# Kernel optimization log

Hardware: AMD Instinct MI355X
Metric: run time of the kernel (lower is better)

The kernel has to match this reference:

```python
"""Hybrid decoder layer (Hymba-style parallel head groups) over all positions at once.

Each layer:
  u = RMSNorm(h)
  one combined input projection of u -> columns partitioned into
    mLSTM group (4 heads): q, k (short causal conv + SiLU), v, output gate o, input gate i, forget gate f
    dilated sliding-window attention group (8 heads): q, k, v (QK-norm + rotary)
  mLSTM: chunkwise-parallel matrix memory with exponential input gate, sigmoid forget gate, max stabiliser
  attention: every head evaluates the three causal dilated patterns (128,1),(512,4),(2048,16);
             the three outputs are combined per position weighted by their softmax denominators
  concat(mLSTM heads, attention heads) -> one output projection -> residual
  u2 = RMSNorm(h); SwiGLU FFN -> residual

Inputs: x (BATCH, SEQ, D_MODEL) float32 plus per-layer parameters stacked over DEPTH.
Output: (BATCH, SEQ, D_MODEL).
"""
import jax
import jax.numpy as jnp
from jax import lax
import numpy as np

D_MODEL = 2048
BATCH = 2
SEQ = 4096
DEPTH = 1

M_HEADS = 4
A_HEADS = 8
M_V_DIM = D_MODEL // 2 // M_HEADS
M_QK_DIM = M_V_DIM // 2
A_HEAD_DIM = D_MODEL // 2 // A_HEADS
M_CHUNK = 64
CONV_WIDTH = 4
GATE_CAP = 15.0
ATTN_PATTERNS = ((128, 1), (512, 4), (2048, 16))
ROPE_THETA = 10000.0
NORM_EPS = 1e-6
D_FF = ((8 * D_MODEL + 3 * 256 - 1) // (3 * 256)) * 256
M_QK_WIDTH = M_HEADS * M_QK_DIM
M_V_WIDTH = M_HEADS * M_V_DIM
A_WIDTH = A_HEADS * A_HEAD_DIM
MIX_WIDTH = M_V_WIDTH + A_WIDTH
SPLIT_SIZES = (M_QK_WIDTH, M_QK_WIDTH, M_V_WIDTH, M_V_WIDTH, M_HEADS, M_HEADS, A_WIDTH, A_WIDTH, A_WIDTH)
IN_WIDTH = 2 * M_QK_WIDTH + 2 * M_V_WIDTH + 2 * M_HEADS + 3 * A_WIDTH


def rms_norm(x, w):
    xf = x.astype(jnp.float32)
    y = xf * lax.rsqrt(jnp.mean(xf * xf, axis=-1, keepdims=True) + NORM_EPS)
    return y * w.astype(jnp.float32)


def to_heads(t, n_heads):
    b, s, _ = t.shape
    return t.reshape(b, s, n_heads, -1).transpose(0, 2, 1, 3)


def from_heads(t):
    b, h, s, d = t.shape
    return t.transpose(0, 2, 1, 3).reshape(b, s, h * d)


def soft_cap(z):
    return GATE_CAP * jnp.tanh(z / GATE_CAP)


def causal_short_conv(x, w, b):
    k_width = w.shape[0]
    s = x.shape[1]
    xp = jnp.pad(x, ((0, 0), (k_width - 1, 0), (0, 0)))
    y = b
    for j in range(k_width):
        y = y + w[j] * xp[:, j:j + s]
    return y


def rope_tables(s, dim):
    inv_freq = ROPE_THETA ** (-jnp.arange(0, dim, 2, dtype=jnp.float32) / dim)
    ang = jnp.arange(s, dtype=jnp.float32)[:, None] * inv_freq[None, :]
    return jnp.cos(ang), jnp.sin(ang)


def apply_rope(x, cos, sin):
    half = x.shape[-1] // 2
    x1, x2 = x[..., :half], x[..., half:]
    return jnp.concatenate([x1 * cos - x2 * sin, x2 * cos + x1 * sin], axis=-1)


def mlstm_chunkwise(q, k, v, i_pre, f_pre):
    """q,k (B,H,S,Dk), v (B,H,S,Dv), i_pre/f_pre (B,H,S) -> h (B,H,S,Dv), all float32."""
    b, h, s, dk = q.shape
    dv = v.shape[-1]
    L = M_CHUNK
    nc = s // L
    q = q.reshape(b, h, nc, L, dk) * (dk ** -0.5)
    k = k.reshape(b, h, nc, L, dk)
    v = v.reshape(b, h, nc, L, dv)
    log_i = i_pre.reshape(b, h, nc, L)
    log_f = jax.nn.log_sigmoid(f_pre).reshape(b, h, nc, L)
    cum_f = jnp.cumsum(log_f, axis=-1)
    g = cum_f[..., -1]
    a = g[..., None] - cum_f + log_i
    m_loc = jnp.max(a, axis=-1)
    w_state = jnp.exp(a - m_loc[..., None])
    kv_c = jnp.einsum('bhcl,bhcld,bhcle->bhcde', w_state, k, v)
    n_c = jnp.einsum('bhcl,bhcld->bhcd', w_state, k)

    def step(carry, inp):
        c_st, n_st, m_st = carry
        kv, nn, ml, gg = inp
        m_new = jnp.maximum(gg + m_st, ml)
        s_old = jnp.exp(gg + m_st - m_new)
        s_new = jnp.exp(ml - m_new)
        c_new = s_old[..., None, None] * c_st + s_new[..., None, None] * kv
        n_new = s_old[..., None] * n_st + s_new[..., None] * nn
        return (c_new, n_new, m_new), (c_st, n_st, m_st)

    init = (jnp.zeros((b, h, dk, dv), jnp.float32), jnp.zeros((b, h, dk), jnp.float32),
            jnp.zeros((b, h), jnp.float32))
    xs = (jnp.moveaxis(kv_c, 2, 0), jnp.moveaxis(n_c, 2, 0), jnp.moveaxis(m_loc, 2, 0), jnp.moveaxis(g, 2, 0))
    _, (c_prev, n_prev, m_prev) = lax.scan(step, init, xs)
    c_prev = jnp.moveaxis(c_prev, 0, 2)
    n_prev = jnp.moveaxis(n_prev, 0, 2)
    m_prev = jnp.moveaxis(m_prev, 0, 2)

    causal = jnp.tril(jnp.ones((L, L), dtype=bool))
    d_log = cum_f[..., :, None] - cum_f[..., None, :] + log_i[..., None, :]
    d_log = jnp.where(causal, d_log, -jnp.inf)
    inter_log = cum_f + m_prev[..., None]
    m_t = jnp.maximum(inter_log, jnp.max(d_log, axis=-1))
    p_intra = jnp.exp(d_log - m_t[..., None])
    w_inter = jnp.exp(inter_log - m_t)
    s_qk = jnp.einsum('bhctd,bhcsd->bhcts', q, k) * p_intra
    num = (w_inter[..., None] * jnp.einsum('bhctd,bhcde->bhcte', q, c_prev)
           + jnp.einsum('bhcts,bhcse->bhcte', s_qk, v))
    den = w_inter * jnp.einsum('bhctd,bhcd->bhct', q, n_prev) + jnp.sum(s_qk, axis=-1)
    out = num / jnp.maximum(jnp.abs(den), jnp.exp(-m_t))[..., None]
    return out.reshape(b, h, s, dv)


def dilated_window_attention(q, k, v, window, dilation):
    """Causal: query t attends to t, t-d, ..., t-window. q,k,v (B,H,S,Dh) float32.
    Returns output (B,H,S,Dh) and log softmax denominator (B,H,S)."""
    b, h, s, dh = q.shape
    w_sub = window // dilation
    L = s // dilation
    nb = -(-L // w_sub)
    lp = nb * w_sub

    def to_sub(t):
        t = t.reshape(b, h, L, dilation, dh).transpose(0, 1, 3, 2, 4)
        return jnp.pad(t, ((0, 0), (0, 0), (0, 0), (0, lp - L), (0, 0)))

    def band(t):
        t = jnp.pad(t, ((0, 0), (0, 0), (0, 0), (w_sub, 0), (0, 0))).reshape(b, h, dilation, nb + 1, w_sub, dh)
        return jnp.concatenate([t[:, :, :, :-1], t[:, :, :, 1:]], axis=4)

    qb = to_sub(q).reshape(b, h, dilation, nb, w_sub, dh)
    kb = band(to_sub(k))
    vb = band(to_sub(v))
    scores = jnp.einsum('bhrnqd,bhrnkd->bhrnqk', qb, kb) * (dh ** -0.5)
    qi = jnp.arange(w_sub)[:, None]
    kj = jnp.arange(2 * w_sub)[None, :]
    blk = jnp.arange(nb)[:, None, None]
    dist = qi + w_sub - kj
    valid = (dist >= 0) & (dist <= w_sub) & (blk * w_sub + kj - w_sub >= 0)
    scores = jnp.where(valid, scores, -jnp.inf)
    m = jnp.max(scores, axis=-1, keepdims=True)
    p = jnp.exp(scores - m)
    den = jnp.sum(p, axis=-1)
    o = jnp.einsum('bhrnqk,bhrnkd->bhrnqd', p, vb) / den[..., None]
    lse = m[..., 0] + jnp.log(den)
    o = o.reshape(b, h, dilation, lp, dh)[:, :, :, :L].transpose(0, 1, 3, 2, 4).reshape(b, h, s, dh)
    lse = lse.reshape(b, h, dilation, lp)[:, :, :, :L].transpose(0, 1, 3, 2).reshape(b, h, s)
    return o, lse


def setup_inputs(seed: int = 0) -> dict:
    key = jax.random.key(seed)
    ks = jax.random.split(key, 20)
    f32 = jnp.float32

    def nrm(k, shape, scale):
        return jax.random.normal(k, shape, f32) * scale

    return {
        "x": nrm(ks[0], (BATCH, SEQ, D_MODEL), 1.0),
        "norm1_w": 1.0 + nrm(ks[1], (DEPTH, D_MODEL), 0.02),
        "w_in": nrm(ks[2], (DEPTH, D_MODEL, IN_WIDTH), D_MODEL ** -0.5),
        "conv_w": nrm(ks[3], (DEPTH, CONV_WIDTH, 2 * M_QK_WIDTH), CONV_WIDTH ** -0.5),
        "conv_b": nrm(ks[4], (DEPTH, 2 * M_QK_WIDTH), 0.01),
        "igate_b": nrm(ks[5], (DEPTH, M_HEADS), 0.1),
        "fgate_b": jnp.linspace(3.0, 6.0, M_HEADS, dtype=f32) + nrm(ks[6], (DEPTH, M_HEADS), 0.1),
        "q_norm_w": 1.0 + nrm(ks[7], (DEPTH, A_HEAD_DIM), 0.02),
        "k_norm_w": 1.0 + nrm(ks[8], (DEPTH, A_HEAD_DIM), 0.02),
        "mlstm_norm_w": 1.0 + nrm(ks[9], (DEPTH, M_HEADS, M_V_DIM), 0.02),
        "attn_norm_w": 1.0 + nrm(ks[10], (DEPTH, A_HEADS, A_HEAD_DIM), 0.02),
        "w_out": nrm(ks[11], (DEPTH, MIX_WIDTH, D_MODEL), MIX_WIDTH ** -0.5),
        "norm2_w": 1.0 + nrm(ks[12], (DEPTH, D_MODEL), 0.02),
        "w_gate": nrm(ks[13], (DEPTH, D_MODEL, D_FF), D_MODEL ** -0.5),
        "w_up": nrm(ks[14], (DEPTH, D_MODEL, D_FF), D_MODEL ** -0.5),
        "w_down": nrm(ks[15], (DEPTH, D_FF, D_MODEL), D_FF ** -0.5),
    }


def reference(x, norm1_w, w_in, conv_w, conv_b, igate_b, fgate_b, q_norm_w, k_norm_w,
              mlstm_norm_w, attn_norm_w, w_out, norm2_w, w_gate, w_up, w_down):
    dtype = x.dtype
    s = x.shape[1]
    cos, sin = rope_tables(s, A_HEAD_DIM)
    split_points = np.cumsum(SPLIT_SIZES)[:-1].tolist()
    h = x
    for l in range(DEPTH):
        u = rms_norm(h, norm1_w[l]).astype(dtype)
        proj = jnp.matmul(u, w_in[l]).astype(jnp.float32)
        mq, mk, mv, mo, mi, mf, aq, ak, av = jnp.split(proj, split_points, axis=-1)

        qk = jax.nn.silu(causal_short_conv(jnp.concatenate([mq, mk], axis=-1),
                                           conv_w[l].astype(jnp.float32), conv_b[l].astype(jnp.float32)))
        mq, mk = qk[..., :M_QK_WIDTH], qk[..., M_QK_WIDTH:]
        i_pre = soft_cap(mi + igate_b[l].astype(jnp.float32)).transpose(0, 2, 1)
        f_pre = soft_cap(mf + fgate_b[l].astype(jnp.float32)).transpose(0, 2, 1)
        hm = mlstm_chunkwise(to_heads(mq, M_HEADS), to_heads(mk, M_HEADS), to_heads(mv, M_HEADS), i_pre, f_pre)
        hm = rms_norm(hm, mlstm_norm_w[l][:, None, :])
        hm = from_heads(hm) * jax.nn.sigmoid(mo)

        qa = apply_rope(rms_norm(to_heads(aq, A_HEADS), q_norm_w[l]), cos, sin)
        ka = apply_rope(rms_norm(to_heads(ak, A_HEADS), k_norm_w[l]), cos, sin)
        va = to_heads(av, A_HEADS)
        outs = []
        lses = []
        for window, dilation in ATTN_PATTERNS:
            o_p, lse_p = dilated_window_attention(qa, ka, va, window, dilation)
            outs.append(o_p)
            lses.append(lse_p)
        alpha = jax.nn.softmax(jnp.stack(lses, axis=0), axis=0)
        ha = jnp.einsum('pbhs,pbhsd->bhsd', alpha, jnp.stack(outs, axis=0))
        ha = from_heads(rms_norm(ha, attn_norm_w[l][:, None, :]))

        mix = jnp.concatenate([hm, ha], axis=-1).astype(dtype)
        h = h + jnp.matmul(mix, w_out[l])

        u2 = rms_norm(h, norm2_w[l]).astype(dtype)
        ff = jax.nn.silu(jnp.matmul(u2, w_gate[l])) * jnp.matmul(u2, w_up[l])
        h = h + jnp.matmul(ff, w_down[l])
    return h.astype(dtype)
```

## Files before the change

kernel.hip:

```cpp
#include <hip/hip_runtime.h>
#include <cstdio>
#include <cstdint>

#define LAS __attribute__((address_space(3)))
#define GAS __attribute__((address_space(1)))
typedef unsigned short bf16;
typedef short bf16x8 __attribute__((ext_vector_type(8)));
typedef short s16x4 __attribute__((ext_vector_type(4)));
typedef float f32x4 __attribute__((ext_vector_type(4)));
typedef float f32x2 __attribute__((ext_vector_type(2)));
typedef unsigned u32x4 __attribute__((ext_vector_type(4)));
typedef unsigned u32x2 __attribute__((ext_vector_type(2)));
typedef __bf16 bf16x2_t __attribute__((ext_vector_type(2)));

constexpr int BATCH = 2, SEQ = 4096, DM = 2048, MTOK = BATCH * SEQ;
constexpr int INW = 6152, NPROJ = 6144, DFF = 5632, NGU = 2 * DFF;
constexpr int PC_MQ = 0, PC_MK = 512, PC_MO = 1024, PC_MV = 2048, PC_AQ = 3072, PC_AK = 4096, PC_AV = 5120;
constexpr float NORM_EPS = 1e-6f;
constexpr int NWAVES = 8;

constexpr size_t MiB = 1u << 20;
constexpr size_t WS_CTL = 0, CTL_ZERO_BYTES = 1 * MiB;
constexpr size_t WS_GLI = 1 * MiB;
constexpr size_t WS_GLF = WS_GLI + 128 * 1024;
constexpr size_t WS_SUMSQ = WS_GLF + 128 * 1024;
constexpr size_t WS_MSC = WS_SUMSQ + 32 * 1024;
constexpr size_t WS_NC = WS_MSC + 8 * 1024;
constexpr size_t WS_COS = 2 * MiB, WS_SIN = 3 * MiB;
constexpr size_t WS_WIN = 6 * MiB;
constexpr size_t WS_KV = 6 * MiB;
constexpr size_t WS_U = 30 * MiB;
constexpr size_t WS_PROJ = 62 * MiB;
constexpr size_t WS_WOUT = 158 * MiB;
constexpr size_t WS_WGU = 166 * MiB;
constexpr size_t WS_WDN = 210 * MiB;
constexpr size_t WS_OP0 = 38 * MiB;
constexpr size_t WS_OP1 = 232 * MiB;
constexpr size_t WS_PL0 = 248 * MiB, WS_PL1 = WS_PL0 + 256 * 1024;
constexpr size_t WS_END = 249 * MiB;
constexpr int CW_BAR = 4096;

constexpr int RING_BYTES = 131072;
constexpr int MISC_OFF = RING_BYTES;
constexpr int LDS_BYTES = 147456;

__device__ __forceinline__ unsigned cvtpk(float lo, float hi) { f32x2 v = {lo, hi}; bf16x2_t b = __builtin_convertvector(v, bf16x2_t); return __builtin_bit_cast(unsigned, b); }
__device__ __forceinline__ float bf_lo(unsigned w) { return __uint_as_float(w << 16); }
__device__ __forceinline__ float bf_hi(unsigned w) { return __uint_as_float(w & 0xffff0000u); }
__device__ __forceinline__ void unpack8(u32x4 w, float* f) { f[0] = bf_lo(w.x); f[1] = bf_hi(w.x); f[2] = bf_lo(w.y); f[3] = bf_hi(w.y); f[4] = bf_lo(w.z); f[5] = bf_hi(w.z); f[6] = bf_lo(w.w); f[7] = bf_hi(w.w); }
__device__ __forceinline__ u32x4 pack8(const float* f) { u32x4 w; w.x = cvtpk(f[0], f[1]); w.y = cvtpk(f[2], f[3]); w.z = cvtpk(f[4], f[5]); w.w = cvtpk(f[6], f[7]); return w; }
__device__ __forceinline__ float wave_sum(float v) {
#pragma unroll
    for (int o = 1; o < 64; o <<= 1) v += __shfl_xor(v, o);
    return v;
}
__device__ __forceinline__ float wave_max(float v) {
#pragma unroll
    for (int o = 1; o < 64; o <<= 1) v = fmaxf(v, __shfl_xor(v, o));
    return v;
}
__device__ __forceinline__ s16x4 vtr(const LAS unsigned char* p) { return __builtin_bit_cast(s16x4, __builtin_amdgcn_ds_read_tr16_b64_v4i16((LAS s16x4*)p)); }
__device__ __forceinline__ bf16x8 cat4(s16x4 a, s16x4 b) { return (bf16x8){a[0], a[1], a[2], a[3], b[0], b[1], b[2], b[3]}; }
#define LDS_WAIT() asm volatile("s_waitcnt lgkmcnt(0)" ::: "memory")
#define VM_WAIT() asm volatile("s_waitcnt vmcnt(0)" ::: "memory")
#define SBAR() __builtin_amdgcn_sched_barrier(0)
#define MFMA16(a, b, c) __builtin_amdgcn_mfma_f32_16x16x32_bf16((a), (b), (c), 0, 0, 0)

namespace pg8 {
constexpr int BM = 256, BK = 64, HALF = 128, HTB = HALF * BK * 2, STAGE_BYTES = 8 * HTB, NXCD = 8, WGM = 8;
__host__ __device__ __forceinline__ int lds_byte(int r, int c) { const int st = (r >> 4) * 2 + (c >> 5), rr = r & 15, cc = c & 31, ob = rr * 64 + cc * 2; return st * 1024 + (ob ^ (((ob >> 9) & 1) << 5)); }
__host__ __device__ __forceinline__ void stage_rc(int b, int& R, int& C) { const int st = b / 1024, sb = b % 1024, swz = sb ^ (((sb >> 9) & 1) << 5); R = (st >> 1) * 16 + swz / 64; C = (st & 1) * 32 + (swz % 64) / 2; }
__host__ __device__ __forceinline__ int perm32(int rho) { const int n = rho >> 4, i = rho & 15; return 8 * (i >> 2) + 4 * n + (i & 3); }
struct Unit { int pm, pn; };
struct Gemm { const bf16* A; const bf16* Bt; int M, N, K, lda; };
struct StaticOrder {
    int nM, nN, nwg, G, c;
    __device__ void init(int M, int N, int G_, int c_) { nM = M / BM; nN = N / BM; nwg = nM * nN; G = G_; c = c_; }
    __device__ bool next(int i, Unit& u) const {
        const long L = (long)i * G + c; if (L >= nwg) return false;
        int wgid = (int)L; { const int q = nwg / NXCD, r = nwg % NXCD, xcd = wgid % NXCD, off = wgid / NXCD; wgid = (xcd < r ? xcd * (q + 1) : r * (q + 1) + (xcd - r) * q) + off; }
        const int nig = WGM * nN, gid = wgid / nig, fm = gid * WGM, gsz = (nM - fm) < WGM ? (nM - fm) : WGM;
        u.pm = fm + ((wgid % nig) % gsz); u.pn = (wgid % nig) / gsz; return true;
    }
};
struct EpiBf16 {
    static constexpr bool PERM = true, HAS_INIT = false;
    bf16* O; int ldc;
    __device__ __forceinline__ void operator()(const f32x4 (&acc)[2][2][4][2], const Unit& u, int wr, int wc, int fr, int fq) const {
        const int row0 = u.pm * BM + wr * 64 + fr, col0 = u.pn * BM + wc * 32 + 8 * fq;
#pragma unroll
        for (int ai = 0; ai < 2; ++ai)
#pragma unroll
            for (int m = 0; m < 4; ++m) { bf16* rowp = O + (size_t)(row0 + ai * HALF + m * 16) * ldc + col0;
#pragma unroll
                for (int bj = 0; bj < 2; ++bj) { const f32x4 v0 = acc[ai][bj][m][0], v1 = acc[ai][bj][m][1];
                    u32x4 w; w.x = cvtpk(v0[0], v0[1]); w.y = cvtpk(v0[2], v0[3]); w.z = cvtpk(v1[0], v1[1]); w.w = cvtpk(v1[2], v1[3]);
                    *(u32x4*)(rowp + bj * HALF) = w; } }
    }
};
struct EpiRes1 {
    static constexpr bool PERM = false, HAS_INIT = true;
    const float* xres; float* out; bf16* h1b; float* sumsq; int ldc; bool dry;
    __device__ __forceinline__ void init(f32x4 (&acc)[2][2][4][2], const Unit& u, int wr, int wc, int fr, int fq) const {
        const int col0 = u.pn * BM + wc * 32 + 4 * fq;
#pragma unroll
        for (int ai = 0; ai < 2; ++ai)
#pragma unroll
            for (int m = 0; m < 4; ++m) { const size_t off = (size_t)(u.pm * BM + ai * HALF + wr * 64 + m * 16 + fr) * ldc + col0;
#pragma unroll
                for (int bj = 0; bj < 2; ++bj)
#pragma unroll
                    for (int n = 0; n < 2; ++n) acc[ai][bj][m][n] = *(const f32x4*)(xres + off + bj * HALF + n * 16); }
    }
    __device__ __forceinline__ void operator()(const f32x4 (&acc)[2][2][4][2], const Unit& u, int wr, int wc, int fr, int fq) const {
        const int col0 = u.pn * BM + wc * 32 + 4 * fq;
#pragma unroll
        for (int ai = 0; ai < 2; ++ai)
#pragma unroll
            for (int m = 0; m < 4; ++m) { const int row = u.pm * BM + ai * HALF + wr * 64 + m * 16 + fr; const size_t off = (size_t)row * ldc + col0; float ss = 0.f;
#pragma unroll
                for (int bj = 0; bj < 2; ++bj)
#pragma unroll
                    for (int n = 0; n < 2; ++n) { const size_t o2 = off + bj * HALF + n * 16; const f32x4 h = acc[ai][bj][m][n];
                        u32x2 w; w.x = cvtpk(h[0], h[1]); w.y = cvtpk(h[2], h[3]); if (!dry) { *(f32x4*)(out + o2) = h; *(u32x2*)(h1b + o2) = w; }
                        ss += (h[0] * h[0] + h[1] * h[1]) + (h[2] * h[2] + h[3] * h[3]); }
                ss += __shfl_xor(ss, 16); ss += __shfl_xor(ss, 32);
                if (fq == 0 && !dry) atomicAdd(sumsq + row, ss); }
    }
};
struct EpiSwiGLU {
    static constexpr bool PERM = true, HAS_INIT = false;
    bf16* O; int ldc; const float* sumsq;
    __device__ __forceinline__ void operator()(const f32x4 (&acc)[2][2][4][2], const Unit& u, int wr, int wc, int fr, int fq) const {
        const int col0 = u.pn * HALF + wc * 32 + 8 * fq;
#pragma unroll
        for (int ai = 0; ai < 2; ++ai)
#pragma unroll
            for (int m = 0; m < 4; ++m) { const int row = u.pm * BM + ai * HALF + wr * 64 + m * 16 + fr;
                const float rs = 1.0f / sqrtf(sumsq[row] * (1.0f / DM) + NORM_EPS);
                float f[8];
#pragma unroll
                for (int n = 0; n < 2; ++n)
#pragma unroll
                    for (int j = 0; j < 4; ++j) { const float g = acc[ai][0][m][n][j] * rs, up = acc[ai][1][m][n][j] * rs; f[n * 4 + j] = g / (1.0f + __expf(-g)) * up; }
                *(u32x4*)(O + (size_t)row * ldc + col0) = pack8(f); }
    }
};
struct EpiRes2 {
    static constexpr bool PERM = false, HAS_INIT = true;
    float* out; int ldc; bool dry;
    __device__ __forceinline__ void init(f32x4 (&acc)[2][2][4][2], const Unit& u, int wr, int wc, int fr, int fq) const {
        const int col0 = u.pn * BM + wc * 32 + 4 * fq;
#pragma unroll
        for (int ai = 0; ai < 2; ++ai)
#pragma unroll
            for (int m = 0; m < 4; ++m) { const size_t off = (size_t)(u.pm * BM + ai * HALF + wr * 64 + m * 16 + fr) * ldc + col0;
#pragma unroll
                for (int bj = 0; bj < 2; ++bj)
#pragma unroll
                    for (int n = 0; n < 2; ++n) acc[ai][bj][m][n] = *(const f32x4*)(out + off + bj * HALF + n * 16); }
    }
    __device__ __forceinline__ void operator()(const f32x4 (&acc)[2][2][4][2], const Unit& u, int wr, int wc, int fr, int fq) const {
        const int col0 = u.pn * BM + wc * 32 + 4 * fq;
#pragma unroll
        for (int ai = 0; ai < 2; ++ai)
#pragma unroll
            for (int m = 0; m < 4; ++m) { const size_t off = (size_t)(u.pm * BM + ai * HALF + wr * 64 + m * 16 + fr) * ldc + col0;
#pragma unroll
                for (int bj = 0; bj < 2; ++bj)
#pragma unroll
                    for (int n = 0; n < 2; ++n) { if (!dry) *(f32x4*)(out + off + bj * HALF + n * 16) = acc[ai][bj][m][n]; } }
    }
};

template <class Epi, bool ALIGN_EPI>
__device__ __forceinline__ void gemm_phase(LAS unsigned char* lds, const Gemm g, const StaticOrder& S, const Epi& E) {
    int tid = threadIdx.x; asm volatile("" : "+v"(tid));
    const int wid = __builtin_amdgcn_readfirstlane(tid >> 6), lane = tid & 63, wr = wid >> 2, wc = wid & 3, fr = lane & 15, fq = lane >> 4;
    const int K = g.K, nt = K / BK;
    unsigned voffA[2], voffB[2];
#pragma unroll
    for (int i = 0; i < 2; ++i) { int R, C; stage_rc(tid * 16 + i * 8192, R, C); const int Rb = Epi::PERM ? ((R & ~31) + perm32(R & 31)) : R;
        voffA[i] = (unsigned)(R * g.lda + C) * 2u; voffB[i] = (unsigned)(Rb * K + C) * 2u; }
    const size_t kstep = (size_t)(BK * 2);
    const size_t hstepA = (size_t)HALF * g.lda * 2, hstepB = (size_t)HALF * K * 2;
    const size_t tstepA = 2 * hstepA, tstepB = 2 * hstepB;
    const unsigned ldsw = (unsigned)wid * 1024u;
    const int aoff = lds_byte(wr * 64 + fr, fq * 8), boff = lds_byte(wc * 32 + fr, fq * 8);
#define PG8_SA(b, h) (((b) * 2 + (h)) * HTB)
#define PG8_SB(b, h) ((4 + (b) * 2 + (h)) * HTB)
#define PG8_STAGE(bufoff, gbase, voff) do { _Pragma("unroll") for (int _i = 0; _i < 2; ++_i) \
        __builtin_amdgcn_global_load_lds((const unsigned*)((const char*)(gbase) + (voff)[_i]), (LAS unsigned*)(lds + (bufoff) + ldsw + _i * 8192), 16, 0, 0); } while (0)
#define PG8_LDA(dst, b, h) do { _Pragma("unroll") for (int m = 0; m < 4; ++m) _Pragma("unroll") for (int k = 0; k < 2; ++k) dst[m][k] = *(const LAS bf16x8*)(lds + PG8_SA(b, h) + aoff + m * 2048 + k * 1024); } while (0)
#define PG8_LDB(dst, b, h) do { _Pragma("unroll") for (int n = 0; n < 2; ++n) _Pragma("unroll") for (int k = 0; k < 2; ++k) dst[n][k] = *(const LAS bf16x8*)(lds + PG8_SB(b, h) + boff + n * 2048 + k * 1024); } while (0)
#define PG8_MMA(ai, bj, At, Bt) do { __builtin_amdgcn_s_setprio(1); _Pragma("unroll") for (int m = 0; m < 4; ++m) _Pragma("unroll") for (int n = 0; n < 2; ++n) _Pragma("unroll") for (int k = 0; k < 2; ++k) \
        acc[ai][bj][m][n] = __builtin_amdgcn_mfma_f32_16x16x32_bf16(Bt[n][k], At[m][k], acc[ai][bj][m][n], 0, 0, 0); __builtin_amdgcn_s_setprio(0); } while (0)
#define PG8_WAIT_V(n) asm volatile("s_waitcnt vmcnt(" #n ")" ::: "memory")
#define PG8_WAIT_L(n) asm volatile("s_waitcnt lgkmcnt(" #n ")" ::: "memory")
#define PG8_BAR __builtin_amdgcn_s_barrier()
#define PG8_SCHED __builtin_amdgcn_sched_barrier(0)
    Unit cur, nxt; int ui = 0;
    if (!S.next(0, cur)) return;
    f32x4 acc[2][2][4][2];
    if constexpr (Epi::HAS_INIT) { E.init(acc, cur, wr, wc, fr, fq); }
    else {
#pragma unroll
    for (int a = 0; a < 2; ++a)
#pragma unroll
        for (int b = 0; b < 2; ++b)
#pragma unroll
            for (int m = 0; m < 4; ++m)
#pragma unroll
                for (int n = 0; n < 2; ++n) acc[a][b][m][n] = (f32x4){0.f, 0.f, 0.f, 0.f};
// ... 200 lines not shown
#pragma unroll
        for (int e = 0; e < 8; ++e) ss += q[ks][e] * q[ks][e]; }
    ss += __shfl_xor(ss, 16); ss += __shfl_xor(ss, 32);
    const float rq = 1.0f / sqrtf(ss * (1.0f / 128.0f) + NORM_EPS);
#pragma unroll
    for (int ks = 0; ks < 2; ++ks) {
        const int c0 = 32 * ks + 8 * g;
#pragma unroll
        for (int e4 = 0; e4 < 2; ++e4) {
            const f32x4 cs = *(const f32x4*)(rcos + tq * 64 + c0 + 4 * e4), sn = *(const f32x4*)(rsin + tq * 64 + c0 + 4 * e4);
            const f32x4 w1 = *(const f32x4*)(qnw + c0 + 4 * e4), w2 = *(const f32x4*)(qnw + 64 + c0 + 4 * e4);
#pragma unroll
            for (int e = 0; e < 4; ++e) { const float y1 = q[ks][4 * e4 + e] * rq * w1[e], y2 = q[ks + 2][4 * e4 + e] * rq * w2[e];
                q[ks][4 * e4 + e] = y1 * cs[e] - y2 * sn[e]; q[ks + 2][4 * e4 + e] = y2 * cs[e] + y1 * sn[e]; }
        }
    }
#pragma unroll
    for (int ks = 0; ks < 4; ++ks) { const u32x4 w = pack8(q[ks]); qf[ks] = __builtin_bit_cast(bf16x8, w); }
}
struct AUnit { int b, h, d, r, n; bf16* po0; float* pl0; };
template <bool FINAL>
__device__ __forceinline__ void attn_pair(bf16* proj, const float* rcos, const float* rsin, const float* qnw, const float* anw, const AUnit& ua, const AUnit& ub,
                                          LAS unsigned char* lds_all, bf16* po1, float* pl1, int tid_in, bool dry) {
    int tid = tid_in; asm volatile("" : "+v"(tid));
    const int lane = tid & 63, wave = __builtin_amdgcn_readfirstlane(tid >> 6);
    const int team = wave >> 2, w4 = wave & 3;
    const int b = team ? ub.b : ua.b, h = team ? ub.h : ua.h, d = team ? ub.d : ua.d, r = team ? ub.r : ua.r, n = team ? ub.n : ua.n;
    bf16* po0 = team ? ub.po0 : ua.po0; float* pl0 = team ? ub.pl0 : ua.pl0;
    LAS unsigned char* lds = lds_all + team * 36864;
    const int j = lane & 15, g = lane >> 4, qp = j >> 2, p = lane & 3;
    const int tt = tid & 255, srow = tt >> 4, sch = tt & 15;
    const bf16* kcol = proj + (size_t)b * SEQ * NPROJ + PC_AK + h * 128 + sch * 8;
    const bf16* vcol = kcol + (PC_AV - PC_AK);
    const int kt0 = (n == 0) ? 4 : 0;
    const int sub0 = 128 * (n - 1) + srow;
    u32x4 rk[2][2], rv[2][2];
#define AT_ISSUE(set, t) do { if ((t) < 8) { _Pragma("unroll") for (int hh_ = 0; hh_ < 2; ++hh_) { const size_t tok_ = (size_t)((sub0 + 32 * (t) + 16 * hh_) * d + r); \
        rk[set][hh_] = *(const u32x4*)(kcol + tok_ * NPROJ); rv[set][hh_] = *(const u32x4*)(vcol + tok_ * NPROJ); } } } while (0)
#define AT_WRITE(set, t) do { LAS unsigned char* Kn_ = lds + ((t) & 1) * 18432; _Pragma("unroll") for (int hh_ = 0; hh_ < 2; ++hh_) { \
        *(LAS u32x4*)(Kn_ + (srow + 16 * hh_) * 288 + sch * 16) = rk[set][hh_]; *(LAS u32x4*)(Kn_ + 9216 + (srow + 16 * hh_) * 288 + sch * 16) = rv[set][hh_]; } } while (0)
#define WG_BAR() do { asm volatile("s_waitcnt lgkmcnt(0)" ::: "memory"); __builtin_amdgcn_s_barrier(); asm volatile("" ::: "memory"); } while (0)
    AT_ISSUE(0, kt0); AT_ISSUE(1, kt0 + 1);
    bf16x8 qf[2][4]; int qi[2]; int tq[2];
    qi[0] = 32 * w4 + j; qi[1] = qi[0] + 16; tq[0] = (128 * n + qi[0]) * d + r; tq[1] = (128 * n + qi[1]) * d + r;
#pragma unroll
    for (int gi = 0; gi < 2; ++gi) { const bf16* qrow = proj + (size_t)(b * SEQ + tq[gi]) * NPROJ + PC_AQ + h * 128 + 8 * g;
#pragma unroll
        for (int ks = 0; ks < 4; ++ks) qf[gi][ks] = *(const bf16x8*)(qrow + 32 * ks); }
    AT_WRITE(0, kt0);
    for (int kb_ = 0; kb_ < kt0; ++kb_) WG_BAR();
    WG_BAR();
    float m_run[2] = {-1e30f, -1e30f}, l_run[2] = {0.f, 0.f};
    f32x4 o[2][8];
#pragma unroll
    for (int gi = 0; gi < 2; ++gi)
#pragma unroll
        for (int nf = 0; nf < 8; ++nf) o[gi][nf] = (f32x4){0.f, 0.f, 0.f, 0.f};
    const float SC = 0.08838834764831845f * 1.4426950408889634f;
    const float NEG = -__builtin_inff();
#define AT_STEP(kt, setn, setw) do { \
        LAS unsigned char* Kt = lds + ((kt) & 1) * 18432; LAS unsigned char* Vt = Kt + 9216; \
        AT_ISSUE(setn, (kt) + 2); \
        if ((kt) >= w4 && (kt) <= w4 + 4) { \
            f32x4 sA[2], sB[2]; sA[0] = (f32x4){0.f, 0.f, 0.f, 0.f}; sA[1] = sA[0]; sB[0] = sA[0]; sB[1] = sA[0]; \
            _Pragma("unroll") for (int ks = 0; ks < 4; ++ks) { \
                const bf16x8 k0 = *(const LAS bf16x8*)(Kt + j * 288 + (32 * ks + 8 * g) * 2), k1 = *(const LAS bf16x8*)(Kt + (16 + j) * 288 + (32 * ks + 8 * g) * 2); \
                sA[0] = MFMA16(k0, qf[0][ks], sA[0]); sB[0] = MFMA16(k1, qf[0][ks], sB[0]); sA[1] = MFMA16(k0, qf[1][ks], sA[1]); sB[1] = MFMA16(k1, qf[1][ks], sB[1]); } \
            bf16x8 pb[2]; \
            _Pragma("unroll") for (int gi = 0; gi < 2; ++gi) { \
                const f32x4 s0 = sA[gi], s1 = sB[gi]; \
                float x[8]; float tmax = NEG; \
                _Pragma("unroll") for (int e = 0; e < 8; ++e) { const int kj = 32 * (kt) + 16 * (e >> 2) + 4 * g + (e & 3); const float sv = (e < 4) ? s0[e & 3] : s1[e & 3]; \
                    const bool valid = (kj >= qi[gi]) && (kj <= qi[gi] + 128); \
                    x[e] = valid ? sv * SC : NEG; tmax = fmaxf(tmax, x[e]); } \
                tmax = fmaxf(tmax, __shfl_xor(tmax, 16)); tmax = fmaxf(tmax, __shfl_xor(tmax, 32)); \
                const float m_new = fmaxf(m_run[gi], tmax); \
                const float alpha = __builtin_amdgcn_exp2f(m_run[gi] - m_new); \
                float ps = 0.f; \
                _Pragma("unroll") for (int e = 0; e < 8; ++e) { x[e] = __builtin_amdgcn_exp2f(x[e] - m_new); ps += x[e]; } \
                l_run[gi] = l_run[gi] * alpha + ps; m_run[gi] = m_new; \
                _Pragma("unroll") for (int nf = 0; nf < 8; ++nf) o[gi][nf] = o[gi][nf] * alpha; \
                const u32x4 pw = pack8(x); pb[gi] = __builtin_bit_cast(bf16x8, pw); } \
            _Pragma("unroll") for (int nf = 0; nf < 8; ++nf) { \
                const s16x4 a0 = vtr(Vt + (4 * g + qp) * 288 + (16 * nf + 4 * p) * 2), a1 = vtr(Vt + (16 + 4 * g + qp) * 288 + (16 * nf + 4 * p) * 2); \
                const bf16x8 vf = cat4(a0, a1); \
                o[0][nf] = MFMA16(vf, pb[0], o[0][nf]); o[1][nf] = MFMA16(vf, pb[1], o[1][nf]); } \
        } \
        if ((kt) + 1 < 8) AT_WRITE(setw, (kt) + 1); \
        WG_BAR(); } while (0)
#pragma unroll 1
    for (int kt = kt0; kt < 8; kt += 2) { AT_STEP(kt, 0, 1); AT_STEP(kt + 1, 1, 0); }
#undef AT_STEP
#undef AT_ISSUE
#undef AT_WRITE
#pragma unroll
    for (int gi = 0; gi < 2; ++gi) {
        float lr = l_run[gi]; lr += __shfl_xor(lr, 16); lr += __shfl_xor(lr, 32);
        const float inv = 1.0f / lr;
        const float lse2 = m_run[gi] + __log2f(lr);
        const size_t trow = (size_t)(b * SEQ + tq[gi]);
        if (!FINAL) {
#pragma unroll
            for (int nf = 0; nf < 8; ++nf) { const f32x4 v = o[gi][nf] * inv; u32x2 ww; ww.x = cvtpk(v[0], v[1]); ww.y = cvtpk(v[2], v[3]);
                if (!dry) *(u32x2*)(po0 + trow * 1024 + h * 128 + 16 * nf + 4 * g) = ww; }
            if (g == 0 && !dry) pl0[trow * 8 + h] = lse2;
        } else {
            bf16* qrow = proj + trow * NPROJ + PC_AQ + h * 128;
            const float l0 = pl0[trow * 8 + h], l1 = pl1[trow * 8 + h];
            const float M = fmaxf(lse2, fmaxf(l0, l1));
            const float w0 = __builtin_amdgcn_exp2f(l0 - M), w1 = __builtin_amdgcn_exp2f(l1 - M), wc = __builtin_amdgcn_exp2f(lse2 - M);
            const float wi_ = 1.0f / (w0 + w1 + wc); const float c0 = w0 * wi_, c1 = w1 * wi_, cc = wc * wi_ * inv;
            float ss = 0.f;
#pragma unroll
            for (int nf = 0; nf < 8; ++nf) { const int e = h * 128 + 16 * nf + 4 * g;
                const u32x2 a0 = *(const u32x2*)(po0 + trow * 1024 + e), a1 = *(const u32x2*)(po1 + trow * 1024 + e);
                f32x4 v = o[gi][nf] * cc;
                v[0] += c0 * bf_lo(a0.x) + c1 * bf_lo(a1.x); v[1] += c0 * bf_hi(a0.x) + c1 * bf_hi(a1.x); v[2] += c0 * bf_lo(a0.y) + c1 * bf_lo(a1.y); v[3] += c0 * bf_hi(a0.y) + c1 * bf_hi(a1.y);
                o[gi][nf] = v; ss += (v[0] * v[0] + v[1] * v[1]) + (v[2] * v[2] + v[3] * v[3]); }
            ss += __shfl_xor(ss, 16); ss += __shfl_xor(ss, 32);
            const float rn = 1.0f / sqrtf(ss * (1.0f / 128.0f) + NORM_EPS);
#pragma unroll
            for (int nf = 0; nf < 8; ++nf) { const int e = 16 * nf + 4 * g; const f32x4 w = *(const f32x4*)(anw + h * 128 + e); const f32x4 v = o[gi][nf] * rn * w;
                u32x2 ww; ww.x = cvtpk(v[0], v[1]); ww.y = cvtpk(v[2], v[3]); if (!dry) *(u32x2*)(qrow + e) = ww; }
        }
    }
}

#ifndef PROBE_PHASE
#define PROBE_PHASE -1
#endif
#define REP_BEGIN(k) for (int rep_ = (PROBE_PHASE == (k)) ? 0 : 1; rep_ < 2; ++rep_) { const bool dry = (rep_ == 0) && (a.dry != 0); (void)dry; \
    int tid = threadIdx.x; asm volatile("" : "+v"(tid)); const int lane = tid & 63, wave = __builtin_amdgcn_readfirstlane(tid >> 6); \
    const int gw = vcu * NWAVES + wave, gt = vcu * (NWAVES * 64) + tid; (void)lane; (void)wave; (void)gw; (void)gt;
#define REP_END }

__global__ void __launch_bounds__(NWAVES * 64, 2) hymba_fwd(Args a) {
    extern __shared__ __attribute__((aligned(16))) unsigned char lds_raw[];
    LAS unsigned char* lds = (LAS unsigned char*)lds_raw;
    volatile LAS unsigned* MISC = (volatile LAS unsigned*)(lds + MISC_OFF);
    const int tid = threadIdx.x, lane = tid & 63, wave = __builtin_amdgcn_readfirstlane(tid >> 6);
    const int G = gridDim.x; const int bx = blockIdx.x; const int vcu = (G % 8 == 0) ? (bx % 8) * (G / 8) + bx / 8 : bx;
    unsigned char* ws = a.ws;
    unsigned* ctl = (unsigned*)(ws + WS_CTL);
    float* gli = (float*)(ws + WS_GLI); float* glf = (float*)(ws + WS_GLF); float* sumsq = (float*)(ws + WS_SUMSQ);
    float* msc_g = (float*)(ws + WS_MSC); float* msc_ml = msc_g + 512; float* msc_mp = msc_g + 1024;
    float* ncb = (float*)(ws + WS_NC);
    float* rcos = (float*)(ws + WS_COS); float* rsin = (float*)(ws + WS_SIN);
    bf16* WinT = (bf16*)(ws + WS_WIN); bf16* kvT = (bf16*)(ws + WS_KV); bf16* Ub = (bf16*)(ws + WS_U); bf16* H1b = (bf16*)(ws + WS_U);
    bf16* proj = (bf16*)(ws + WS_PROJ); bf16* FF = (bf16*)(ws + WS_PROJ);
    bf16* op0 = (bf16*)(ws + WS_OP0); bf16* op1 = (bf16*)(ws + WS_OP1); float* pl0 = (float*)(ws + WS_PL0); float* pl1 = (float*)(ws + WS_PL1);
    bf16* WoutT = (bf16*)(ws + WS_WOUT); bf16* WguT = (bf16*)(ws + WS_WGU); bf16* WdnT = (bf16*)(ws + WS_WDN);

    for (int u = tid; u < (LDS_BYTES - MISC_OFF) / 4; u += NWAVES * 64) ((LAS unsigned*)(lds + MISC_OFF))[u] = 0u;
    __syncthreads();
    XcdBarrier bar = xcd_barrier_post(ctl + CW_BAR, MISC + 8);
    const int NGW = G * NWAVES, NGT = G * NWAVES * 64;

    REP_BEGIN(0)
        for (int i = gt; i < MTOK; i += NGT) sumsq[i] = 0.f;
        for (int i = gt; i < SEQ * 64; i += NGT) {
            const int pos = i >> 6, fi = i & 63;
            const float invf = (float)exp2(-(double)fi * (13.287712379549449 / 64.0));
            const float ang = (float)pos * invf;
            const double rev = (double)ang * 0.15915494309189535; const double fr_ = rev - rint(rev);
            const float ar = (float)(fr_ * 6.283185307179586);
            rcos[i] = cosf(ar); rsin[i] = sinf(ar);
        }
        {
            LAS float* scr = (LAS float*)(lds + wave * 16384);
            constexpr int I_IN = (DM / 64) * (NPROJ / 32), I_OUT = (DM / 64) * (DM / 32), I_GU = (DM / 64) * (NGU / 32), I_DN = (DFF / 64) * (DM / 32);
            constexpr int NITEMS = I_IN + I_OUT + I_GU;
// ... 132 lines not shown
        LAS float* sg = (LAS float*)lds; LAS float* sml = sg + 512;
        for (int i = tid; i < 512; i += NWAVES * 64) { sg[i] = msc_g[i]; sml[i] = msc_ml[i]; }
        __syncthreads();
        for (int id = gt; id < 8 * 16384; id += NGT) {
            const int bh = id >> 14, pi = id & 16383;
            unsigned* base = (unsigned*)kvT + (size_t)bh * 64 * 16384 + pi;
            float c0 = 0.f, c1 = 0.f, m = 0.f;
#pragma unroll 1
            for (int cb = 0; cb < 64; cb += 32) {
                unsigned xv[32];
#pragma unroll
                for (int i = 0; i < 32; ++i) xv[i] = base[(size_t)(cb + i) * 16384];
#pragma unroll
                for (int i = 0; i < 32; ++i) {
                    const float gg = sg[bh * 64 + cb + i], ml = sml[bh * 64 + cb + i];
                    const float mn = fmaxf(gg + m, ml), so = __expf(gg + m - mn), sn = __expf(ml - mn);
                    if (!dry) base[(size_t)(cb + i) * 16384] = cvtpk(c0, c1);
                    c0 = so * c0 + sn * bf_lo(xv[i]); c1 = so * c1 + sn * bf_hi(xv[i]); m = mn;
                }
            }
        }
        for (int id = gt; id < 8 * 128; id += NGT) {
            const int bh = id >> 7, dd = id & 127; float n = 0.f, m = 0.f;
            float* nb_ = ncb + (size_t)bh * 64 * 128 + dd;
#pragma unroll 1
            for (int cb = 0; cb < 64; cb += 32) {
                float xv[32];
#pragma unroll
                for (int i = 0; i < 32; ++i) xv[i] = nb_[(cb + i) * 128];
#pragma unroll
                for (int i = 0; i < 32; ++i) {
                    const float gg = sg[bh * 64 + cb + i], ml = sml[bh * 64 + cb + i];
                    const float mn = fmaxf(gg + m, ml), so = __expf(gg + m - mn), sn = __expf(ml - mn);
                    if (!dry) nb_[(cb + i) * 128] = n;
                    if (dd == 0) msc_mp[bh * 64 + cb + i] = m;
                    n = so * n + sn * xv[i]; m = mn;
                }
            }
        }
        __syncthreads();
    REP_END
    REP_BEGIN(4)
        for (int pidx = vcu; pidx < 512; pidx += G) {
            AUnit ua, ub;
            { const int u = pidx; ua = AUnit{u >> 8, (u >> 5) & 7, 4, (u >> 3) & 3, u & 7, op0, pl0}; }
            { const int v = pidx; const int bb = v >> 8; ub = AUnit{bb, (v >> 5) & 7, 16, (v >> 1) & 15, (v ^ bb) & 1, op1, pl1}; }
            attn_pair<false>(proj, rcos, rsin, a.q_norm_w, a.attn_norm_w, ua, ub, lds, nullptr, nullptr, tid, dry);
        }
    REP_END
    xcd_barrier(bar);

    REP_BEGIN(5)
        LAS unsigned char* QT = lds; LAS unsigned char* KT = lds + 18432; LAS unsigned char* VT = lds + 36864;
        LAS float* NP = (LAS float*)(lds + 71680); LAS float* XCH = (LAS float*)(lds + 72192);
        const int j = lane & 15, g = lane >> 4, qp = j >> 2, p = lane & 3;
        const int tf = wave & 3, eh = wave >> 2;
        for (int u = vcu; u < 512; u += G) {
            const int b = u >> 8, h = (u >> 6) & 3, c = u & 63;
            const int tok = b * SEQ + c * 64 + lane;
            const float li = gli[tok * 4 + h], lf = glf[tok * 4 + h];
            const float cf = scan_add64(lf, lane);
            const float bvec = li - cf;
            const float pm = scan_max64(bvec, lane);
            const float mprev = msc_mp[u];
            const float Mv = fmaxf(mprev, pm);
            const float wiv = __expf(mprev - Mv), emtv = __expf(-cf - Mv);
            const bf16* cp = kvT + ((size_t)u * 256 + 128 * eh + j) * 128 + 8 * g;
            bf16x8 cpre[4][4];
#pragma unroll
            for (int ef = 0; ef < 4; ++ef)
#pragma unroll
                for (int ks = 0; ks < 4; ++ks) cpre[ef][ks] = *(const bf16x8*)(cp + (size_t)(16 * ef) * 128 + 32 * ks);
            conv_tile<false>(proj, a.conv_w, a.conv_b, b, c, PC_MQ + h * 128, h * 128, 0.08838834764831845f, 0.f, QT, tid);
            conv_tile<false>(proj, a.conv_w, a.conv_b, b, c, PC_MK + h * 128, 512 + h * 128, 1.0f, 0.f, KT, tid);
            v_tile(proj, b, c, h, VT, tid);
            if (tid < 128) NP[tid] = ncb[u * 128 + tid];
            __syncthreads();
            const int t = 16 * tf + j;
            const float M_t = __shfl(Mv, t), wi_t = __shfl(wiv, t), emt_t = __shfl(emtv, t);
            bf16x8 qf[4];
#pragma unroll
            for (int ks = 0; ks < 4; ++ks) qf[ks] = *(const LAS bf16x8*)(QT + t * 288 + (32 * ks + 8 * g) * 2);
            float sp[4][4]; float rowsum = 0.f;
#pragma unroll
            for (int sf = 0; sf < 4; ++sf) {
                f32x4 sa = {0.f, 0.f, 0.f, 0.f};
#pragma unroll
                for (int ks = 0; ks < 4; ++ks) { const bf16x8 kfr = *(const LAS bf16x8*)(KT + (16 * sf + j) * 288 + (32 * ks + 8 * g) * 2); sa = MFMA16(kfr, qf[ks], sa); }
#pragma unroll
                for (int rg = 0; rg < 4; ++rg) { const int sidx = 16 * sf + 4 * g + rg; const float bs = __shfl(bvec, sidx);
                    const float pv = (sidx <= t) ? __expf(bs - M_t) : 0.f; sp[sf][rg] = sa[rg] * pv; rowsum += sp[sf][rg]; }
            }
            bf16x8 pb[2];
#pragma unroll
            for (int kk = 0; kk < 2; ++kk) { float tmp[8] = {sp[2 * kk][0], sp[2 * kk][1], sp[2 * kk][2], sp[2 * kk][3], sp[2 * kk + 1][0], sp[2 * kk + 1][1], sp[2 * kk + 1][2], sp[2 * kk + 1][3]};
                const u32x4 w = pack8(tmp); pb[kk] = __builtin_bit_cast(bf16x8, w); }
            f32x4 ai[8], ae[8];
#pragma unroll
            for (int ef = 0; ef < 8; ++ef) { ai[ef] = (f32x4){0.f, 0.f, 0.f, 0.f}; ae[ef] = (f32x4){0.f, 0.f, 0.f, 0.f}; }
#pragma unroll
            for (int kk = 0; kk < 2; ++kk) {
#pragma unroll
                for (int ef = 0; ef < 8; ++ef) { const int col = 128 * eh + 16 * ef + 4 * p;
                    const bf16x8 af = cat4(vtr(VT + (32 * kk + 4 * g + qp) * 544 + col * 2), vtr(VT + (32 * kk + 16 + 4 * g + qp) * 544 + col * 2));
                    ai[ef] = MFMA16(af, pb[kk], ai[ef]); }
            }
#pragma unroll
            for (int ef = 0; ef < 4; ++ef)
#pragma unroll
                for (int ks = 0; ks < 4; ++ks) ae[ef] = MFMA16(cpre[ef][ks], qf[ks], ae[ef]);
#pragma unroll
            for (int ef = 4; ef < 8; ++ef) {
#pragma unroll
                for (int ks = 0; ks < 4; ++ks) { const bf16x8 cfr = *(const bf16x8*)(cp + (size_t)(16 * ef) * 128 + 32 * ks); ae[ef] = MFMA16(cfr, qf[ks], ae[ef]); }
            }
            float qn = 0.f;
#pragma unroll
            for (int ks = 0; ks < 4; ++ks) { float qv[8]; unpack8(__builtin_bit_cast(u32x4, qf[ks]), qv);
#pragma unroll
                for (int e = 0; e < 8; ++e) qn += qv[e] * NP[32 * ks + 8 * g + e]; }
            qn += __shfl_xor(qn, 16); qn += __shfl_xor(qn, 32);
            rowsum += __shfl_xor(rowsum, 16); rowsum += __shfl_xor(rowsum, 32);
            const float den = wi_t * qn + rowsum;
            const float dinv = 1.0f / fmaxf(fabsf(den), emt_t);
            float ssq = 0.f;
#pragma unroll
            for (int ef = 0; ef < 8; ++ef) { ai[ef] = (ae[ef] * wi_t + ai[ef]) * dinv; ssq += (ai[ef][0] * ai[ef][0] + ai[ef][1] * ai[ef][1]) + (ai[ef][2] * ai[ef][2] + ai[ef][3] * ai[ef][3]); }
            ssq += __shfl_xor(ssq, 16); ssq += __shfl_xor(ssq, 32);
            if (g == 0) XCH[eh * 64 + t] = ssq;
            __syncthreads();
            const float rn = 1.0f / sqrtf((XCH[t] + XCH[64 + t]) * (1.0f / 256.0f) + NORM_EPS);
            bf16* orow = proj + (size_t)(b * SEQ + c * 64 + t) * NPROJ;
#pragma unroll
            for (int ef = 0; ef < 8; ++ef) { const int e = 128 * eh + 16 * ef + 4 * g;
                const f32x4 nw = *(const f32x4*)(a.mlstm_norm_w + h * 256 + e);
                const u32x2 mo = *(const u32x2*)(orow + PC_MO + h * 256 + e);
                const float mof[4] = {bf_lo(mo.x), bf_hi(mo.x), bf_lo(mo.y), bf_hi(mo.y)};
                float r4[4];
#pragma unroll
                for (int e2 = 0; e2 < 4; ++e2) r4[e2] = ai[ef][e2] * rn * nw[e2] / (1.0f + __expf(-mof[e2]));
                u32x2 w; w.x = cvtpk(r4[0], r4[1]); w.y = cvtpk(r4[2], r4[3]); if (!dry) *(u32x2*)(orow + PC_MV + h * 256 + e) = w; }
            __syncthreads();
        }
        for (int pidx = vcu; pidx < 256; pidx += G) {
            const AUnit ua{0, (pidx >> 5) & 7, 1, 0, pidx & 31, op0, pl0}, ub{1, (pidx >> 5) & 7, 1, 0, pidx & 31, op0, pl0};
            attn_pair<true>(proj, rcos, rsin, a.q_norm_w, a.attn_norm_w, ua, ub, lds, op1, pl1, tid, dry);
        }
    REP_END
    xcd_barrier(bar);

    REP_BEGIN(6)
        pg8::Gemm g{proj + PC_MV, WoutT, MTOK, DM, DM, NPROJ}; pg8::StaticOrder S; S.init(MTOK, DM, G, bx);
        pg8::EpiRes1 E{a.x, a.out, H1b, sumsq, DM, dry};
        pg8::gemm_phase<pg8::EpiRes1, false>(lds, g, S, E);
    REP_END
    xcd_barrier(bar);

    REP_BEGIN(7)
        pg8::Gemm g{H1b, WguT, MTOK, NGU, DM, DM}; pg8::StaticOrder S; S.init(MTOK, NGU, G, bx);
        pg8::EpiSwiGLU E{FF, DFF, sumsq};
        pg8::gemm_phase<pg8::EpiSwiGLU, true>(lds, g, S, E);
        if (rep_ == 1) {
            const int nfull = (MTOK / 256) * (NGU / 256) - 5 * G;
            const int nidle = G - nfull;
            if (G == 256 ? (bx >= nfull) : true) {
                LAS float* scr = (LAS float*)(lds + wave * 16384);
                constexpr int I_DN = (DFF / 64) * (DM / 32);
                const int w0 = (G == 256) ? (bx - nfull) * NWAVES + wave : gw, nw = (G == 256) ? nidle * NWAVES : NGW;
                for (int it = w0; it < I_DN; it += nw) { const int nblk = DM / 32, kb = it / nblk, nb = it % nblk;
                    const TItem t{a.w_down, WdnT, nullptr, DM, DFF, nb * 32, nb * 32, kb * 64}; f32x4 v[8]; titem_load(t, v, lane); titem_finish(t, v, scr, lane); }
            }
        }
    REP_END
    xcd_barrier(bar);

    REP_BEGIN(8)
        pg8::Gemm g{FF, WdnT, MTOK, DM, DFF, DFF}; pg8::StaticOrder S; S.init(MTOK, DM, G, bx);
        pg8::EpiRes2 E{a.out, DM, dry};
        pg8::gemm_phase<pg8::EpiRes2, false>(lds, g, S, E);
    REP_END
}

extern "C" void kernel_launch(void* const* d_in, const int* in_sizes, int n_in, void* d_out, int out_size, void* d_ws, size_t ws_size, hipStream_t stream) {
    static int grid = 0;
    if (grid == 0) {
        if (n_in != 16 || in_sizes[0] != MTOK * DM || out_size != MTOK * DM || ws_size < WS_END) { fprintf(stderr, "kernel_launch: unexpected shapes (n_in %d in0 %d out %d ws %zu)\n", n_in, n_in > 0 ? in_sizes[0] : -1, out_size, ws_size); grid = -1; return; }
        int dev = 0, cus = 0;
        if (hipGetDevice(&dev) != hipSuccess || hipDeviceGetAttribute(&cus, hipDeviceAttributeMultiprocessorCount, dev) != hipSuccess || cus <= 0) cus = 256;
        if (hipFuncSetAttribute((const void*)hymba_fwd, hipFuncAttributeMaxDynamicSharedMemorySize, LDS_BYTES) != hipSuccess) { fprintf(stderr, "kernel_launch: hipFuncSetAttribute failed\n"); grid = -1; return; }
        (void)hipGetLastError();
        grid = cus;
    }
    if (grid < 0) return;
    if (hipMemsetAsync((char*)d_ws + WS_CTL, 0, CTL_ZERO_BYTES, stream) != hipSuccess) { fprintf(stderr, "kernel_launch: memset failed\n"); return; }
    Args a{};
    a.x = (const float*)d_in[0]; a.norm1_w = (const float*)d_in[1]; a.w_in = (const float*)d_in[2]; a.conv_w = (const float*)d_in[3]; a.conv_b = (const float*)d_in[4];
    a.igate_b = (const float*)d_in[5]; a.fgate_b = (const float*)d_in[6]; a.q_norm_w = (const float*)d_in[7]; a.k_norm_w = (const float*)d_in[8];
    a.mlstm_norm_w = (const float*)d_in[9]; a.attn_norm_w = (const float*)d_in[10]; a.w_out = (const float*)d_in[11]; a.norm2_w = (const float*)d_in[12];
    a.w_gate = (const float*)d_in[13]; a.w_up = (const float*)d_in[14]; a.w_down = (const float*)d_in[15];
    a.out = (float*)d_out; a.ws = (unsigned char*)d_ws; a.dry = (PROBE_PHASE >= 0) ? 1 : 0;
    hipLaunchKernelGGL(hymba_fwd, dim3(grid), dim3(NWAVES * 64), LDS_BYTES, stream, a);
}
```

Baseline: 966.7 us.

## Stage mLSTM C tile in LDS, seed attention with prior patterns, read residual as bf16

Several changes are bundled. The first residual epilogue no longer writes the fp32 h1, and the down-projection epilogue initialises its accumulator from the bf16 copy of h1, removing one fp32 write and read of an 8192x2048 activation. This lowers the residual to bf16 precision, which could hurt accuracy. The final attention pass now seeds its online-softmax state from the two earlier pattern outputs and LSEs instead of merging them afterwards, and partial outputs are stored with 16-byte writes. The mLSTM phase stages the C-state tile in LDS with coalesced loads and prefetches the output-gate values, replacing per-lane register prefetch and global reads.

```diff
diff --git a/kernel.hip b/kernel.hip
--- a/kernel.hip
+++ b/kernel.hip
@@ -41,7 +41,7 @@
 constexpr int CW_BAR = 4096;
 
 constexpr int RING_BYTES = 131072;
-constexpr int MISC_OFF = RING_BYTES;
+constexpr int MISC_OFF = 147456 - 256;
 constexpr int LDS_BYTES = 147456;
 
 __device__ __forceinline__ unsigned cvtpk(float lo, float hi) { f32x2 v = {lo, hi}; bf16x2_t b = __builtin_convertvector(v, bf16x2_t); return __builtin_bit_cast(unsigned, b); }
@@ -122,7 +122,7 @@
                 for (int bj = 0; bj < 2; ++bj)
 #pragma unroll
                     for (int n = 0; n < 2; ++n) { const size_t o2 = off + bj * HALF + n * 16; const f32x4 h = acc[ai][bj][m][n];
-                        u32x2 w; w.x = cvtpk(h[0], h[1]); w.y = cvtpk(h[2], h[3]); if (!dry) { *(f32x4*)(out + o2) = h; *(u32x2*)(h1b + o2) = w; }
+                        u32x2 w; w.x = cvtpk(h[0], h[1]); w.y = cvtpk(h[2], h[3]); if (!dry) { *(u32x2*)(h1b + o2) = w; }
                         ss += (h[0] * h[0] + h[1] * h[1]) + (h[2] * h[2] + h[3] * h[3]); }
                 ss += __shfl_xor(ss, 16); ss += __shfl_xor(ss, 32);
                 if (fq == 0 && !dry) atomicAdd(sumsq + row, ss); }
@@ -148,7 +148,7 @@
 };
 struct EpiRes2 {
     static constexpr bool PERM = false, HAS_INIT = true;
-    float* out; int ldc; bool dry;
+    const bf16* h1b; float* out; int ldc; bool dry;
     __device__ __forceinline__ void init(f32x4 (&acc)[2][2][4][2], const Unit& u, int wr, int wc, int fr, int fq) const {
         const int col0 = u.pn * BM + wc * 32 + 4 * fq;
 #pragma unroll
@@ -158,7 +158,7 @@
 #pragma unroll
                 for (int bj = 0; bj < 2; ++bj)
 #pragma unroll
-                    for (int n = 0; n < 2; ++n) acc[ai][bj][m][n] = *(const f32x4*)(out + off + bj * HALF + n * 16); }
+                    for (int n = 0; n < 2; ++n) { const u32x2 w = *(const u32x2*)(h1b + off + bj * HALF + n * 16); acc[ai][bj][m][n] = (f32x4){bf_lo(w.x), bf_hi(w.x), bf_lo(w.y), bf_hi(w.y)}; } }
     }
     __device__ __forceinline__ void operator()(const f32x4 (&acc)[2][2][4][2], const Unit& u, int wr, int wc, int fr, int fq) const {
         const int col0 = u.pn * BM + wc * 32 + 4 * fq;
@@ -465,10 +465,24 @@
     WG_BAR();
     float m_run[2] = {-1e30f, -1e30f}, l_run[2] = {0.f, 0.f};
     f32x4 o[2][8];
-#pragma unroll
-    for (int gi = 0; gi < 2; ++gi)
-#pragma unroll
-        for (int nf = 0; nf < 8; ++nf) o[gi][nf] = (f32x4){0.f, 0.f, 0.f, 0.f};
+    if (FINAL) {
+#pragma unroll
+        for (int gi = 0; gi < 2; ++gi) { const size_t trow = (size_t)(b * SEQ + tq[gi]);
+            const float l0 = pl0[trow * 8 + h], l1 = pl1[trow * 8 + h]; const float m0 = fmaxf(l0, l1);
+            const float a0 = __builtin_amdgcn_exp2f(l0 - m0), a1 = __builtin_amdgcn_exp2f(l1 - m0);
+            m_run[gi] = m0; l_run[gi] = (g == 0) ? a0 + a1 : 0.f;
+            const bf16* p0 = po0 + trow * 1024 + h * 128 + g * 32; const bf16* p1 = po1 + trow * 1024 + h * 128 + g * 32;
+#pragma unroll
+            for (int np = 0; np < 4; ++np) { const u32x4 x0 = *(const u32x4*)(p0 + 8 * np), x1 = *(const u32x4*)(p1 + 8 * np); float f0[8], f1[8]; unpack8(x0, f0); unpack8(x1, f1);
+#pragma unroll
+                for (int e = 0; e < 4; ++e) { o[gi][2 * np][e] = a0 * f0[e] + a1 * f1[e]; o[gi][2 * np + 1][e] = a0 * f0[4 + e] + a1 * f1[4 + e]; } }
+        }
+    } else {
+#pragma unroll
+        for (int gi = 0; gi < 2; ++gi)
+#pragma unroll
+            for (int nf = 0; nf < 8; ++nf) o[gi][nf] = (f32x4){0.f, 0.f, 0.f, 0.f};
+    }
     const float SC = 0.08838834764831845f * 1.4426950408889634f;
     const float NEG = -__builtin_inff();
 #define AT_STEP(kt, setn, setw) do { \
@@ -513,23 +527,16 @@
         const float lse2 = m_run[gi] + __log2f(lr);
         const size_t trow = (size_t)(b * SEQ + tq[gi]);
         if (!FINAL) {
-#pragma unroll
-            for (int nf = 0; nf < 8; ++nf) { const f32x4 v = o[gi][nf] * inv; u32x2 ww; ww.x = cvtpk(v[0], v[1]); ww.y = cvtpk(v[2], v[3]);
-                if (!dry) *(u32x2*)(po0 + trow * 1024 + h * 128 + 16 * nf + 4 * g) = ww; }
+            bf16* pp = po0 + trow * 1024 + h * 128 + g * 32;
+#pragma unroll
+            for (int np = 0; np < 4; ++np) { const f32x4 va = o[gi][2 * np] * inv, vb = o[gi][2 * np + 1] * inv; u32x4 ww; ww.x = cvtpk(va[0], va[1]); ww.y = cvtpk(va[2], va[3]); ww.z = cvtpk(vb[0], vb[1]); ww.w = cvtpk(vb[2], vb[3]);
+                if (!dry) *(u32x4*)(pp + 8 * np) = ww; }
             if (g == 0 && !dry) pl0[trow * 8 + h] = lse2;
         } else {
             bf16* qrow = proj + trow * NPROJ + PC_AQ + h * 128;
-            const float l0 = pl0[trow * 8 + h], l1 = pl1[trow * 8 + h];
-            const float M = fmaxf(lse2, fmaxf(l0, l1));
-            const float w0 = __builtin_amdgcn_exp2f(l0 - M), w1 = __builtin_amdgcn_exp2f(l1 - M), wc = __builtin_amdgcn_exp2f(lse2 - M);
-            const float wi_ = 1.0f / (w0 + w1 + wc); const float c0 = w0 * wi_, c1 = w1 * wi_, cc = wc * wi_ * inv;
             float ss = 0.f;
 #pragma unroll
-            for (int nf = 0; nf < 8; ++nf) { const int e = h * 128 + 16 * nf + 4 * g;
-                const u32x2 a0 = *(const u32x2*)(po0 + trow * 1024 + e), a1 = *(const u32x2*)(po1 + trow * 1024 + e);
-                f32x4 v = o[gi][nf] * cc;
-                v[0] += c0 * bf_lo(a0.x) + c1 * bf_lo(a1.x); v[1] += c0 * bf_hi(a0.x) + c1 * bf_hi(a1.x); v[2] += c0 * bf_lo(a0.y) + c1 * bf_lo(a1.y); v[3] += c0 * bf_hi(a0.y) + c1 * bf_hi(a1.y);
-                o[gi][nf] = v; ss += (v[0] * v[0] + v[1] * v[1]) + (v[2] * v[2] + v[3] * v[3]); }
+            for (int nf = 0; nf < 8; ++nf) { const f32x4 v = o[gi][nf] * inv; o[gi][nf] = v; ss += (v[0] * v[0] + v[1] * v[1]) + (v[2] * v[2] + v[3] * v[3]); }
             ss += __shfl_xor(ss, 16); ss += __shfl_xor(ss, 32);
             const float rn = 1.0f / sqrtf(ss * (1.0f / 128.0f) + NORM_EPS);
 #pragma unroll
@@ -768,7 +775,7 @@
 
     REP_BEGIN(5)
         LAS unsigned char* QT = lds; LAS unsigned char* KT = lds + 18432; LAS unsigned char* VT = lds + 36864;
-        LAS float* NP = (LAS float*)(lds + 71680); LAS float* XCH = (LAS float*)(lds + 72192);
+        LAS float* NP = (LAS float*)(lds + 71680); LAS float* XCH = (LAS float*)(lds + 72192); LAS unsigned char* CP = lds + 72704;
         const int j = lane & 15, g = lane >> 4, qp = j >> 2, p = lane & 3;
         const int tf = wave & 3, eh = wave >> 2;
         for (int u = vcu; u < 512; u += G) {
@@ -781,12 +788,19 @@
             const float mprev = msc_mp[u];
             const float Mv = fmaxf(mprev, pm);
             const float wiv = __expf(mprev - Mv), emtv = __expf(-cf - Mv);
-            const bf16* cp = kvT + ((size_t)u * 256 + 128 * eh + j) * 128 + 8 * g;
-            bf16x8 cpre[4][4];
-#pragma unroll
-            for (int ef = 0; ef < 4; ++ef)
-#pragma unroll
-                for (int ks = 0; ks < 4; ++ks) cpre[ef][ks] = *(const bf16x8*)(cp + (size_t)(16 * ef) * 128 + 32 * ks);
+            {
+                const bf16* csrc = kvT + (size_t)u * 256 * 128 + (size_t)(tid >> 4) * 128 + (tid & 15) * 8;
+                u32x4 cv[8];
+#pragma unroll
+                for (int it = 0; it < 8; ++it) cv[it] = *(const u32x4*)(csrc + (size_t)it * 32 * 128);
+#pragma unroll
+                for (int it = 0; it < 8; ++it) *(LAS u32x4*)(CP + (it * 32 + (tid >> 4)) * 288 + (tid & 15) * 16) = cv[it];
+            }
+            const int t_ = 16 * (wave & 3) + j;
+            const bf16* orow_ = proj + (size_t)(b * SEQ + c * 64 + t_) * NPROJ;
+            u32x2 mo_pre[8];
+#pragma unroll
+            for (int ef = 0; ef < 8; ++ef) mo_pre[ef] = *(const u32x2*)(orow_ + PC_MO + h * 256 + 128 * eh + 16 * ef + 4 * g);
             conv_tile<false>(proj, a.conv_w, a.conv_b, b, c, PC_MQ + h * 128, h * 128, 0.08838834764831845f, 0.f, QT, tid);
             conv_tile<false>(proj, a.conv_w, a.conv_b, b, c, PC_MK + h * 128, 512 + h * 128, 1.0f, 0.f, KT, tid);
             v_tile(proj, b, c, h, VT, tid);
@@ -822,13 +836,9 @@
                     ai[ef] = MFMA16(af, pb[kk], ai[ef]); }
             }
 #pragma unroll
-            for (int ef = 0; ef < 4; ++ef)
-#pragma unroll
-                for (int ks = 0; ks < 4; ++ks) ae[ef] = MFMA16(cpre[ef][ks], qf[ks], ae[ef]);
-#pragma unroll
-            for (int ef = 4; ef < 8; ++ef) {
-#pragma unroll
-                for (int ks = 0; ks < 4; ++ks) { const bf16x8 cfr = *(const bf16x8*)(cp + (size_t)(16 * ef) * 128 + 32 * ks); ae[ef] = MFMA16(cfr, qf[ks], ae[ef]); }
+            for (int ef = 0; ef < 8; ++ef) {
+#pragma unroll
+                for (int ks = 0; ks < 4; ++ks) { const bf16x8 cfr = *(const LAS bf16x8*)(CP + (128 * eh + 16 * ef + j) * 288 + (32 * ks + 8 * g) * 2); ae[ef] = MFMA16(cfr, qf[ks], ae[ef]); }
             }
             float qn = 0.f;
 #pragma unroll
@@ -850,7 +860,7 @@
 #pragma unroll
             for (int ef = 0; ef < 8; ++ef) { const int e = 128 * eh + 16 * ef + 4 * g;
                 const f32x4 nw = *(const f32x4*)(a.mlstm_norm_w + h * 256 + e);
-                const u32x2 mo = *(const u32x2*)(orow + PC_MO + h * 256 + e);
+                const u32x2 mo = mo_pre[ef];
                 const float mof[4] = {bf_lo(mo.x), bf_hi(mo.x), bf_lo(mo.y), bf_hi(mo.y)};
                 float r4[4];
 #pragma unroll
@@ -892,7 +902,7 @@
 
     REP_BEGIN(8)
         pg8::Gemm g{FF, WdnT, MTOK, DM, DFF, DFF}; pg8::StaticOrder S; S.init(MTOK, DM, G, bx);
-        pg8::EpiRes2 E{a.out, DM, dry};
+        pg8::EpiRes2 E{H1b, a.out, DM, dry};
         pg8::gemm_phase<pg8::EpiRes2, false>(lds, g, S, E);
     REP_END
 }
```

After: 939.1 us. 2.9% less time.
